# Kernel tuning notes

Measured on AMD Instinct MI355X. Metric: run time of the kernel, lower is better.

The kernel has to match this reference:

```python
import math
import jax, jax.numpy as jnp
from jax import lax
import numpy as np

D_MODEL = 1024
BATCH = 8
SEQ = 2048
DEPTH = 4
DEC_BATCH = 128
DEC_SEQ = 1

HG_HEADS = 8
HG_DK = 128
HG_DV = D_MODEL // HG_HEADS
HG_WIDTH = HG_HEADS * HG_DK
HG_VWIDTH = HG_HEADS * HG_DV
HG_CHUNK = 32
SSM_EXPAND = 2
SSM_INNER = SSM_EXPAND * D_MODEL
SSM_HEADDIM = 64
SSM_HEADS = SSM_INNER // SSM_HEADDIM
SSM_GROUPS = 8
SSM_HPG = SSM_HEADS // SSM_GROUPS
SSM_STATE = 128
SSM_CONV = 4
SSM_CONV_CH = SSM_INNER + 2 * SSM_GROUPS * SSM_STATE
SSM_CHUNK = 64
D_FF = 4 * D_MODEL
N_ADA = 6
EPS = 1e-6
IN_SIZES = (HG_WIDTH, HG_WIDTH, HG_VWIDTH, HG_VWIDTH, SSM_INNER, SSM_CONV_CH, SSM_HEADS, D_MODEL, D_MODEL)
IN_WIDTH = sum(IN_SIZES)
IN_OFFSETS = tuple(int(v) for v in np.cumsum(IN_SIZES)[:-1])


def _rmsnorm(x, w):
    xf = x.astype(jnp.float32)
    xf = xf * lax.rsqrt(jnp.mean(jnp.square(xf), axis=-1, keepdims=True) + EPS)
    return (xf * w.astype(jnp.float32)).astype(x.dtype)


def _chunk(a, C):
    B, T = a.shape[:2]
    pad = (-T) % C
    a = jnp.pad(a, [(0, 0), (0, pad)] + [(0, 0)] * (a.ndim - 2))
    a = a.reshape((B, (T + pad) // C, C) + a.shape[2:])
    return jnp.moveaxis(a, 1, 0)


def _unchunk(a, T):
    a = jnp.moveaxis(a, 0, 1)
    a = a.reshape((a.shape[0], -1) + a.shape[3:])
    return a[:, :T]


def _hgrn2_recurrence(q, k, v, logf, S0):
    T = q.shape[1]
    C = min(HG_CHUNK, T)
    xs = tuple(_chunk(a, C) for a in (q, k, v, logf))
    causal = jnp.tril(jnp.ones((C, C), dtype=bool))[None, :, :, None, None]

    def step(S, inp):
        qc, kc, vc, gc = inp
        b = jnp.cumsum(gc, axis=1)
        b_end = b[:, -1]
        o_inter = jnp.einsum('bihd,bhde->bihe', qc * jnp.exp(b), S)
        rel = b[:, :, None] - b[:, None, :]
        decay = jnp.exp(jnp.where(causal, rel, -jnp.inf))
        scores = jnp.einsum('bihd,bjhd,bijhd->bhij', qc, kc, decay)
        o_intra = jnp.einsum('bhij,bjhe->bihe', scores, vc)
        S = jnp.exp(b_end)[..., None] * S + jnp.einsum(
            'bjhd,bjhe->bhde', kc * jnp.exp(b_end[:, None] - b), vc)
        return S, o_inter + o_intra

    S, o = lax.scan(step, S0, xs)
    return _unchunk(o, T), S


def _ssd_recurrence(x, la, Bm, Cm, h0):
    T = x.shape[1]
    C = min(SSM_CHUNK, T)
    xs = tuple(_chunk(a, C) for a in (x, la, Bm, Cm))
    causal = jnp.tril(jnp.ones((C, C), dtype=bool))[None, :, :, None, None]

    def step(h, inp):
        xc, lc, bc, cc = inp
        cum = jnp.cumsum(lc, axis=1)
        y_inter = jnp.einsum('bign,bgkpn,bigk->bigkp', cc, h, jnp.exp(cum))
        rel = cum[:, :, None] - cum[:, None, :]
        L = jnp.exp(jnp.where(causal, rel, -jnp.inf))
        cb = jnp.einsum('bign,bjgn->bgij', cc, bc)
        y_intra = jnp.einsum('bgij,bijgk,bjgkp->bigkp', cb, L, xc)
        h = jnp.exp(cum[:, -1])[..., None, None] * h + jnp.einsum(
            'bjgn,bjgk,bjgkp->bgkpn', bc, jnp.exp(cum[:, -1:] - cum), xc)
        return h, y_inter + y_intra

    h, y = lax.scan(step, h0, xs)
    return _unchunk(y, T), h


def _causal_conv(u, prev, w, b):
    T = u.shape[1]
    full = jnp.concatenate([prev, u], axis=1)
    y = b + sum(full[:, j:j + T] * w[j] for j in range(SSM_CONV))
    return y, full[:, -(SSM_CONV - 1):]


def _layer(x, c, S_hg, h_ssm, conv_prev, p, lb, first_layer):
    f32 = jnp.float32
    Bsz, T, _ = x.shape
    mod = jnp.dot(jax.nn.silu(c), p['w_ada']) + p['b_ada']
    sh1, sc1, g1, sh2, sc2, g2 = [m[:, None, :] for m in jnp.split(mod, N_ADA, axis=-1)]
    h = _rmsnorm(x, p['norm_mix']) * (1 + sc1) + sh1
    proj = h @ p['w_in']
    q, f, i, og, z, xbc, dt, ga, gb = jnp.split(proj, IN_OFFSETS, axis=-1)

    ff = f.astype(f32)
    if first_layer:
        logf = jax.nn.log_sigmoid(ff)
        k = jax.nn.sigmoid(-ff)
    else:
        fg = lb + (1 - lb) * jax.nn.sigmoid(ff)
        logf = jnp.log(fg)
        k = 1 - fg
    qh = (jax.nn.silu(q.astype(f32)) * HG_DK ** -0.5).reshape(Bsz, T, HG_HEADS, HG_DK)
    kh = k.reshape(Bsz, T, HG_HEADS, HG_DK)
    lh = logf.reshape(Bsz, T, HG_HEADS, HG_DK)
    vh = i.astype(f32).reshape(Bsz, T, HG_HEADS, HG_DV)
    o_hg, S_new = _hgrn2_recurrence(qh, kh, vh, lh, S_hg.astype(f32))
    o_hg = _rmsnorm(o_hg, p['hg_norm']) * jax.nn.silu(og.astype(f32).reshape(Bsz, T, HG_HEADS, HG_DV))
    o_hg = o_hg.reshape(Bsz, T, HG_VWIDTH).astype(x.dtype)

    xbc_c, conv_new = _causal_conv(xbc, conv_prev.astype(xbc.dtype), p['conv_w'], p['conv_b'])
    xbc_c = jax.nn.silu(xbc_c).astype(f32)
    xs_, Bm, Cm = jnp.split(xbc_c, [SSM_INNER, SSM_INNER + SSM_GROUPS * SSM_STATE], axis=-1)
    dtv = jax.nn.softplus(dt.astype(f32) + p['dt_bias'].astype(f32))
    A = -jnp.exp(p['a_log'].astype(f32))
    la = (dtv * A).reshape(Bsz, T, SSM_GROUPS, SSM_HPG)
    xh = xs_.reshape(Bsz, T, SSM_GROUPS, SSM_HPG, SSM_HEADDIM)
    y, h_new = _ssd_recurrence(
        xh * dtv.reshape(Bsz, T, SSM_GROUPS, SSM_HPG, 1), la,
        Bm.reshape(Bsz, T, SSM_GROUPS, SSM_STATE), Cm.reshape(Bsz, T, SSM_GROUPS, SSM_STATE),
        h_ssm.astype(f32).reshape(Bsz, SSM_GROUPS, SSM_HPG, SSM_HEADDIM, SSM_STATE))
    y = y + p['d_skip'].astype(f32).reshape(SSM_GROUPS, SSM_HPG, 1) * xh
    y = y.reshape(Bsz, T, SSM_INNER) * jax.nn.silu(z.astype(f32))
    y = _rmsnorm(y.reshape(Bsz, T, SSM_GROUPS, SSM_INNER // SSM_GROUPS),
                 p['ssm_norm'].reshape(SSM_GROUPS, SSM_INNER // SSM_GROUPS))
    y = y.reshape(Bsz, T, SSM_INNER).astype(x.dtype)

    bma, bmb = jnp.split(p['b_merge'], 2, axis=-1)
    u = jax.nn.sigmoid(ga + bma) * (o_hg @ p['w_br_a']) + jax.nn.sigmoid(gb + bmb) * (y @ p['w_br_b'])
    x = x + g1 * (u @ p['w_out'])

    h2 = _rmsnorm(x, p['norm_mlp']) * (1 + sc2) + sh2
    x = x + g2 * (jnp.square(jax.nn.relu(h2 @ p['w_up'])) @ p['w_down'])

    S_out = S_new.astype(x.dtype)
    h_out = h_new.reshape(Bsz, SSM_HEADS, SSM_HEADDIM, SSM_STATE).astype(x.dtype)
    return x, S_out, h_out, conv_new.astype(x.dtype)


def setup_inputs(seed: int = 0) -> dict:
    key = jax.random.key(seed)
    ks = jax.random.split(key, 32)
    D = D_MODEL

    def nrm(k, shape, s):
        return s * jax.random.normal(k, shape, jnp.float32)

    dt0 = jnp.exp(jax.random.uniform(ks[16], (DEPTH, SSM_HEADS), jnp.float32,
                                     math.log(1e-3), math.log(1e-1)))
    return {
        'x_prompt': nrm(ks[0], (BATCH, SEQ, D), 1.0),
        'x_sample': nrm(ks[1], (DEC_BATCH, DEC_SEQ, D), 1.0),
        'state_hgrn': nrm(ks[2], (DEPTH, DEC_BATCH, HG_HEADS, HG_DK, HG_DV), 0.5),
        'state_ssm': nrm(ks[3], (DEPTH, DEC_BATCH, SSM_HEADS, SSM_HEADDIM, SSM_STATE), 0.5),
        'state_conv': nrm(ks[4], (DEPTH, DEC_BATCH, SSM_CONV - 1, SSM_CONV_CH), 1.0),
        'c_prompt': nrm(ks[5], (BATCH, D), 1.0),
        'c_sample': nrm(ks[6], (DEC_BATCH, D), 1.0),
        'w_ada': nrm(ks[7], (DEPTH, D, N_ADA * D), 0.5 * D ** -0.5),
        'b_ada': nrm(ks[8], (DEPTH, N_ADA * D), 0.01),
        'norm_mix': 1.0 + nrm(ks[9], (DEPTH, D), 0.05),
        'w_in': nrm(ks[10], (DEPTH, D, IN_WIDTH), D ** -0.5),
        'b_merge': nrm(ks[11], (DEPTH, 2 * D), 0.01),
        'lower_bounds': nrm(ks[12], (DEPTH, HG_WIDTH), 0.1),
        'hg_norm': 1.0 + nrm(ks[13], (DEPTH, HG_DV), 0.05),
        'conv_w': nrm(ks[14], (DEPTH, SSM_CONV, SSM_CONV_CH), SSM_CONV ** -0.5),
        'conv_b': nrm(ks[15], (DEPTH, SSM_CONV_CH), 0.01),
        'dt_bias': dt0 + jnp.log(-jnp.expm1(-dt0)),
        'a_log': jnp.log(jax.random.uniform(ks[17], (DEPTH, SSM_HEADS), jnp.float32, 1.0, 16.0)),
        'd_skip': 1.0 + nrm(ks[18], (DEPTH, SSM_HEADS), 0.05),
        'ssm_norm': 1.0 + nrm(ks[19], (DEPTH, SSM_INNER), 0.05),
        'w_br_a': nrm(ks[20], (DEPTH, HG_VWIDTH, D), HG_VWIDTH ** -0.5),
        'w_br_b': nrm(ks[21], (DEPTH, SSM_INNER, D), SSM_INNER ** -0.5),
        'w_out': nrm(ks[22], (DEPTH, D, D), D ** -0.5),
        'norm_mlp': 1.0 + nrm(ks[23], (DEPTH, D), 0.05),
        'w_up': nrm(ks[24], (DEPTH, D, D_FF), D ** -0.5),
        'w_down': nrm(ks[25], (DEPTH, D_FF, D), D_FF ** -0.5),
        'norm_final': 1.0 + nrm(ks[26], (D,), 0.05),
    }


def reference(x_prompt, x_sample, state_hgrn, state_ssm, state_conv, c_prompt, c_sample,
              w_ada, b_ada, norm_mix, w_in, b_merge, lower_bounds, hg_norm, conv_w, conv_b,
              dt_bias, a_log, d_skip, ssm_norm, w_br_a, w_br_b, w_out, norm_mlp, w_up, w_down,
              norm_final):
    lbs = jnp.cumsum(jax.nn.softmax(lower_bounds.astype(jnp.float32), axis=0), axis=0)
    lbs = lbs - lbs[0:1]
    dt = x_prompt.dtype
    xp, xs = x_prompt, x_sample
    hg_p, ssm_p, cv_p, hg_s, ssm_s, cv_s = [], [], [], [], [], []
    for l in range(DEPTH):
        p = {'w_ada': w_ada[l], 'b_ada': b_ada[l], 'norm_mix': norm_mix[l], 'w_in': w_in[l],
             'b_merge': b_merge[l], 'hg_norm': hg_norm[l], 'conv_w': conv_w[l], 'conv_b': conv_b[l],
             'dt_bias': dt_bias[l], 'a_log': a_log[l], 'd_skip': d_skip[l], 'ssm_norm': ssm_norm[l],
             'w_br_a': w_br_a[l], 'w_br_b': w_br_b[l], 'w_out': w_out[l], 'norm_mlp': norm_mlp[l],
             'w_up': w_up[l], 'w_down': w_down[l]}
        first = l == 0
        xp, s1, s2, s3 = _layer(
            xp, c_prompt,
            jnp.zeros((xp.shape[0], HG_HEADS, HG_DK, HG_DV), dt),
            jnp.zeros((xp.shape[0], SSM_HEADS, SSM_HEADDIM, SSM_STATE), dt),
            jnp.zeros((xp.shape[0], SSM_CONV - 1, SSM_CONV_CH), dt),
            p, lbs[l], first)
        hg_p.append(s1); ssm_p.append(s2); cv_p.append(s3)
        xs, t1, t2, t3 = _layer(xs, c_sample, state_hgrn[l], state_ssm[l], state_conv[l],
                                p, lbs[l], first)
        hg_s.append(t1); ssm_s.append(t2); cv_s.append(t3)
    y_prompt = _rmsnorm(xp, norm_final)
    y_sample = _rmsnorm(xs, norm_final)
    return (y_prompt, y_sample, jnp.stack(hg_p), jnp.stack(ssm_p), jnp.stack(cv_p),
            jnp.stack(hg_s), jnp.stack(ssm_s), jnp.stack(cv_s))
```

## Files before the change

### kernel.hip

```cpp
#include <hip/hip_runtime.h>
#include <cstdio>
#include <cstdint>

constexpr int D = 1024, NB = 8, SEQ = 2048, DEPTH = 4, NSB = 128;
constexpr int MP = NB * SEQ;
constexpr int MS = NSB;
constexpr int MR = MP + MS;
constexpr int MT = 16640;
constexpr int HG_H = 8, HG_DK = 128, HG_DV = 128;
constexpr int SSM_INNER = 2048, SSM_P = 64, SSM_HEADS = 32, SSM_G = 8, SSM_HPG = 4, SSM_N = 128, SSM_CH = 4096;
constexpr int DFF = 4096, NADA = 6;
constexpr int IN_WIDTH = 12320;
constexpr int LDP = 12544;
constexpr int PC_Q = 0, PC_F = 1024, PC_I = 2048, PC_OG = 3072, PC_Z = 4096, PC_XBC = 6144, PC_GA = 10240, PC_GB = 11264, PC_DT = 12288;
constexpr int NCOND = NB + NSB;
constexpr int MODLD = DEPTH * NADA * D;
constexpr float EPS = 1e-6f;

enum { I_XP = 0, I_XS, I_SHG, I_SSSM, I_SCONV, I_CP, I_CS, I_WADA, I_BADA, I_NMIX, I_WIN, I_BMERGE, I_LB, I_HGN, I_CONVW, I_CONVB, I_DTB, I_ALOG, I_DSKIP,
       I_SSMN, I_WBRA, I_WBRB, I_WOUT, I_NMLP, I_WUP, I_WDOWN, I_NFIN, N_IN };

constexpr size_t O_YP = 0;
constexpr size_t O_YS = O_YP + (size_t)MP * D;
constexpr size_t O_HGP = O_YS + (size_t)MS * D;
// ... 1048 lines not shown
        const float v = siluf_(a);
        if (tid < 256) sx[tid] = v; else if (tid < 384) sB[tid - 256] = v; else sC[tid - 384] = v;
        float* co = conv_out + (size_t)b * 3 * 4096; co[chx] = r1; co[4096 + chx] = r2; co[8192 + chx] = cur;
        if (tid < 4) { const float dv = softplusf_(dtr + dtbv); sdt[tid] = dv; sdec[tid] = __expf(dv * (-__expf(alg))); } }
    sync_threads();
    const int n4 = tid & 31, pr_ = tid >> 5;
    const f32x4 Bv = *(const LAS f32x4*)(sB + 4 * n4), Cv = *(const LAS f32x4*)(sC + 4 * n4);
    float* op = state_out + ((size_t)(b * 32 + grp * 4)) * 8192 + tid * 4;
    const int bgn = bg_next >= 0 ? bg_next : bg; const float* np = state_in + ((size_t)((bgn >> 3) * 32 + (bgn & 7) * 4)) * 8192 + tid * 4;
#pragma unroll
    for (int it = 0; it < 16; ++it) { const int k = it >> 2, p = (it & 3) * 16 + pr_; const float xdt = sx[k * 64 + p] * sdt[k];
        const f32x4 hn = st[it] * sdec[k] + Bv * xdt; LAUNDER_PTR(op); *(f32x4*)op = hn; op += 2048;
        LAUNDER_PTR(np); if (bg_next >= 0) st[it] = *(const f32x4*)np; np += 2048;
        const f32x4 t = hn * Cv; float y = (t[0] + t[1]) + (t[2] + t[3]); y = row32_sum(y);
        if ((lane & 31) == 0) sy[k * 64 + p] = y; }
    sync_threads();
    float yv = 0.f;
    if (tid < 256) { const int k = tid >> 6; const float z = bf2f(proj[row * LDP + PC_Z + grp * 256 + tid]);
        yv = (sy[tid] + d_skip[grp * 4 + k] * sx[tid]) * siluf_(z);
        float ss = yv * yv; ss = row32_sum(ss); if ((lane & 31) == 0) sred[tid >> 5] = ss; }
    sync_threads();
    if (tid < 256) { float tot = 0.f;
#pragma unroll
        for (int r = 0; r < 8; ++r) tot += sred[r];
        ybuf[row * 2048 + grp * 256 + tid] = f2bf(yv * rsqrtf(tot * (1.f / 256.f) + EPS) * ssm_norm[grp * 256 + tid]); }
    sync_threads();
    (void)w;
}

static_assert(SD_END <= LDS_BYTES - 256, "LDS map");
static_assert(8 * 16384 <= LDS_BYTES - 256, "skinny LDS");
constexpr int SK_PART = 128 * 32 * 4;
template <int RT, class Epi>
__device__ __forceinline__ void skinny_gemm(const bf16* A, size_t lda, const bf16* Bt, int K, int N, const Epi& epi, int wg, int wg_first, int wg_count, int tid, LAS unsigned char* lds, int nrb = 1) {
    const int lane = tid & 63, w = tid >> 6, c = lane & 15, g = lane >> 4;
    constexpr int NRG = 8 / RT;
    const int upb = (N / 32) * NRG, nunit = upb * nrb, ksteps = K / 256;
    int me = wg - wg_first; if (me < 0 || me >= wg_count) return;
    for (int s = me; s < nunit; s += wg_count) {
        const int rb = s / upb, sr = s - rb * upb; const int n0 = 32 * (sr / NRG), r0 = rb * 128 + (sr % NRG) * (16 * RT);
        f32x4 acc[RT][2];
#pragma unroll
        for (int rt = 0; rt < RT; ++rt) { acc[rt][0] = (f32x4){0.f, 0.f, 0.f, 0.f}; acc[rt][1] = (f32x4){0.f, 0.f, 0.f, 0.f}; }
        const bf16* ap = A + (size_t)(r0 + c) * lda + (size_t)w * (K / 8) + 8 * g;
        const bf16* bp = Bt + (size_t)(n0 + c) * K + (size_t)w * (K / 8) + 8 * g;
#pragma unroll 4
        for (int ks = 0; ks < ksteps; ++ks) {
            bf16x8 af[RT], bfr[2];
#pragma unroll
            for (int rt = 0; rt < RT; ++rt) af[rt] = *(const bf16x8*)(ap + (size_t)(16 * rt) * lda + 32 * ks);
            bfr[0] = *(const bf16x8*)(bp + 32 * ks); bfr[1] = *(const bf16x8*)(bp + (size_t)16 * K + 32 * ks);
#pragma unroll
            for (int rt = 0; rt < RT; ++rt) { acc[rt][0] = mfma16(af[rt], bfr[0], acc[rt][0]); acc[rt][1] = mfma16(af[rt], bfr[1], acc[rt][1]); }
        }
        LAS float* part = (LAS float*)(lds + w * SK_PART);
#pragma unroll
        for (int rt = 0; rt < RT; ++rt)
#pragma unroll
            for (int nt = 0; nt < 2; ++nt)
#pragma unroll
                for (int r = 0; r < 4; ++r) part[(16 * rt + 4 * g + r) * 32 + 16 * nt + c] = acc[rt][nt][r];
        sync_threads();
        if (RT == 8 || tid < 64 * RT) {
            const int row = tid >> 2, c8 = (tid & 3) * 8;
            f32x4 v0 = (f32x4){0.f, 0.f, 0.f, 0.f}, v1 = (f32x4){0.f, 0.f, 0.f, 0.f};
#pragma unroll
            for (int ww = 0; ww < 8; ++ww) { const LAS float* pp = (const LAS float*)(lds + ww * SK_PART) + row * 32 + c8; v0 = v0 + *(const LAS f32x4*)pp; v1 = v1 + *(const LAS f32x4*)(pp + 4); }
            epi(r0 + row, n0 + c8, v0, v1);
        }
        sync_threads();
    }
}
struct SkStoreBf16 { bf16* O; int ld; int act;
    __device__ __forceinline__ void operator()(int row, int col, f32x4 v0, f32x4 v1) const {
        if (act) {
#pragma unroll
            for (int j = 0; j < 4; ++j) { const float a = fmaxf(v0[j], 0.f), b = fmaxf(v1[j], 0.f); v0[j] = a * a; v1[j] = b * b; } }
        v4u o; o.x = pk2(v0[0], v0[1]); o.y = pk2(v0[2], v0[3]); o.z = pk2(v1[0], v1[1]); o.w = pk2(v1[2], v1[3]);
        *(v4u*)(O + (size_t)row * ld + col) = o; } };
__device__ __forceinline__ void sk_unpack8(const v4u w, f32x4& lo, f32x4& hi) {
    lo = (f32x4){__uint_as_float(w.x << 16), __uint_as_float(w.x & 0xffff0000u), __uint_as_float(w.y << 16), __uint_as_float(w.y & 0xffff0000u)};
    hi = (f32x4){__uint_as_float(w.z << 16), __uint_as_float(w.z & 0xffff0000u), __uint_as_float(w.w << 16), __uint_as_float(w.w & 0xffff0000u)}; }
struct SkGateA { bf16* T; const bf16* G; int ldg; const float* bm;
    __device__ __forceinline__ void operator()(int row, int col, f32x4 v0, f32x4 v1) const {
        f32x4 g0, g1; sk_unpack8(*(const v4u*)(G + (size_t)row * ldg + col), g0, g1);
        const f32x4 b0 = *(const f32x4*)(bm + col), b1 = *(const f32x4*)(bm + col + 4);
#pragma unroll
        for (int j = 0; j < 4; ++j) { v0[j] *= sigmoidf_(g0[j] + b0[j]); v1[j] *= sigmoidf_(g1[j] + b1[j]); }
        v4u o; o.x = pk2(v0[0], v0[1]); o.y = pk2(v0[2], v0[3]); o.z = pk2(v1[0], v1[1]); o.w = pk2(v1[2], v1[3]);
        *(v4u*)(T + (size_t)row * 1024 + col) = o; } };
struct SkGateB { const bf16* T; bf16* U; const bf16* G; int ldg; const float* bm;
    __device__ __forceinline__ void operator()(int row, int col, f32x4 v0, f32x4 v1) const {
        f32x4 g0, g1; sk_unpack8(*(const v4u*)(G + (size_t)row * ldg + col), g0, g1);
        const f32x4 b0 = *(const f32x4*)(bm + col), b1 = *(const f32x4*)(bm + col + 4);
        f32x4 t0, t1; sk_unpack8(*(const v4u*)(T + (size_t)row * 1024 + col), t0, t1);
#pragma unroll
        for (int j = 0; j < 4; ++j) { v0[j] = t0[j] + v0[j] * sigmoidf_(g0[j] + b0[j]); v1[j] = t1[j] + v1[j] * sigmoidf_(g1[j] + b1[j]); }
        v4u o; o.x = pk2(v0[0], v0[1]); o.y = pk2(v0[2], v0[3]); o.z = pk2(v1[0], v1[1]); o.w = pk2(v1[2], v1[3]);
        *(v4u*)(U + (size_t)row * 1024 + col) = o; } };
struct SkRes { bf16* X; const float* gate; int ldgate;
    __device__ __forceinline__ void operator()(int row, int col, f32x4 v0, f32x4 v1) const {
        const float* gp = gate + (size_t)row * ldgate + col; bf16* xp = X + (size_t)row * 1024 + col;
        f32x4 x0, x1; sk_unpack8(*(const v4u*)xp, x0, x1);
        const f32x4 o0 = x0 + *(const f32x4*)gp * v0, o1 = x1 + *(const f32x4*)(gp + 4) * v1;
        v4u o; o.x = pk2(o0[0], o0[1]); o.y = pk2(o0[2], o0[3]); o.z = pk2(o1[0], o1[1]); o.w = pk2(o1[2], o1[3]); *(v4u*)xp = o; } };

template <int TB>
__device__ __forceinline__ void hgrn_seq(const bf16* proj, const float* lbs_l, const float* hgn_l, const float* state_in, float* state_out, bf16* ohg, int row_base, int T, int bh, int tid,
                                         LAS unsigned char* smem) {
    const int b = bh >> 3, h = bh & 7, lane = tid & 63, wv = tid >> 6;
    typedef float (LAS * arr_t)[128];
    arr_t sQ = (arr_t)(smem), sG = (arr_t)(smem + TB * 512), sK = (arr_t)(smem + 2 * TB * 512);
    LAS float* sRed = (LAS float*)(smem + 3 * TB * 512);
    float S[128];
    if (state_in) {
        const float* sp = state_in + (size_t)bh * 16384 + tid;
#pragma unroll
        for (int c = 0; c < 16; ++c) { asm volatile("" : "+v"(sp));
#pragma unroll
            for (int j = 0; j < 8; ++j) S[c * 8 + j] = sp[j * 128];
            sp += 1024; }
    } else {
#pragma unroll
        for (int d = 0; d < 128; ++d) S[d] = 0.f;
    }
    const float lb = lbs_l[h * 128 + tid], hn = hgn_l[tid];
    for (int t0 = 0; t0 < T; t0 += TB) {
        float v[TB], og[TB], o[TB];
#pragma unroll
        for (int tt = 0; tt < TB; ++tt) { v[tt] = 0.f; og[tt] = 0.f;
            if (t0 + tt < T) { const bf16* pr = proj + (size_t)(row_base + b * T + t0 + tt) * LDP + h * 128 + tid;
                const float q = bf2f(pr[PC_Q]), f = bf2f(pr[PC_F]); v[tt] = bf2f(pr[PC_I + hg_vpos(tid) - tid]); og[tt] = bf2f(pr[PC_OG]);
                const float fg = lb + (1.f - lb) * sigmoidf_(f);
// ... 116 lines not shown
    RecurBufs rb{(bf16*)(ws + WS_PROJ), (bf16*)(ws + WS_XBCC), (float*)(ws + WS_DTV), (float*)(ws + WS_CUM), (float*)(ws + WS_CV), (float*)(ws + WS_SSEG), (float*)(ws + WS_DSEG),
                 (float*)(ws + WS_HSEG), (float*)(ws + WS_TSEG), (bf16*)(ws + WS_OHG), (bf16*)(ws + WS_Y)};
    const float* lbs_l = (const float*)(ws + WS_LBS) + l * 1024; float* out = p.out;
    const float* hgn = p.in[I_HGN] + l * HG_DV;
    const float* cw = p.in[I_CONVW] + (size_t)l * 4 * SSM_CH; const float* cb = p.in[I_CONVB] + l * SSM_CH; const float* dtb = p.in[I_DTB] + l * SSM_HEADS;
    const float* alog = p.in[I_ALOG] + l * SSM_HEADS; const float* dsk = p.in[I_DSKIP] + l * SSM_HEADS; const float* ssmn = p.in[I_SSMN] + l * SSM_INNER;
#define TID_L() int tl_ = tid; asm volatile("" : "+v"(tl_)); const int t = tl_
#define R1_PROMPT() do { \
        if (!skip_hgrn1) for (int u = wg; u < 256; u += G) { TID_L(); hgrn_pass1(rb, lbs_l, u, t, lds); } \
        for (int rep = 0; rep < REP_S1; ++rep) for (int u = wg; u < 256; u += G) { TID_L(); ssd_pass1(rb, cw, cb, dtb, alog, out + O_CVP + (size_t)l * NB * 3 * SSM_CH, u, t, lds); } } while (0)
#define R1_SAMPLE() do { for (int rep = 0; rep < REP_SS; ++rep) { \
        {   const float* shg = p.in[I_SHG] + (size_t)l * NSB * HG_H * HG_DK * HG_DV; f32x4 sa[8];        \
            if (wg < NSB * HG_H) { TID_L(); hgrn_sample_load(sa, shg, wg, t); } \
            for (int u = wg; u < NSB * HG_H; u += G) { TID_L(); const int un = u + G < NSB * HG_H ? u + G : -1; \
                hgrn_sample_step(rb.proj, lbs_l, hgn, shg, out + O_HGS + (size_t)l * NSB * HG_H * HG_DK * HG_DV, rb.ohg, u, t, lds, sa, un); } } \
        {   const float* sss = p.in[I_SSSM] + (size_t)l * NSB * SSM_HEADS * SSM_P * SSM_N; f32x4 sa[16]; \
            if (wg < NSB * SSM_G) { TID_L(); ssd_sample_load(sa, sss, wg, t); } \
            for (int u = wg; u < NSB * SSM_G; u += G) { TID_L(); const int un = u + G < NSB * SSM_G ? u + G : -1; \
                ssd_sample_step(rb.proj, cw, cb, dtb, alog, dsk, ssmn, sss, p.in[I_SCONV] + (size_t)l * NSB * 3 * SSM_CH, \
                                out + O_SSMS + (size_t)l * NSB * SSM_HEADS * SSM_P * SSM_N, out + O_CVS + (size_t)l * NSB * 3 * SSM_CH, rb.y, u, t, lds, sa, un); } } } } while (0)
    if (((wg >> 3) & 1) == 0) { R1_PROMPT(); R1_SAMPLE(); } else { R1_SAMPLE(); R1_PROMPT(); }
#undef R1_PROMPT
#undef R1_SAMPLE
}
__device__ __forceinline__ void phase_recur2(const P& p, int l, LAS unsigned char* lds, int tid_in) {
    unsigned char* ws = p.ws; asm volatile("" : "+s"(ws)); int tid_ = tid_in; asm volatile("" : "+v"(tid_)); const int tid = tid_, G = gridDim.x, wg = blockIdx.x;
    RecurBufs rb{(bf16*)(ws + WS_PROJ), (bf16*)(ws + WS_XBCC), (float*)(ws + WS_DTV), (float*)(ws + WS_CUM), (float*)(ws + WS_CV), (float*)(ws + WS_SSEG), (float*)(ws + WS_DSEG),
                 (float*)(ws + WS_HSEG), (float*)(ws + WS_TSEG), (bf16*)(ws + WS_OHG), (bf16*)(ws + WS_Y)};
    float* out = p.out;
    for (int rep = 0; rep < REP_H2; ++rep) for (int u = wg; u < 256; u += G) { TID_L(); hgrn_pass2(rb, p.in[I_HGN] + l * HG_DV, out + O_HGP + (size_t)l * NB * HG_H * HG_DK * HG_DV, u, t, lds); }
    for (int rep = 0; rep < REP_S2; ++rep) for (int u = wg; u < 256; u += G) { TID_L(); ssd_pass2(rb, p.in[I_DSKIP] + l * SSM_HEADS, p.in[I_SSMN] + l * SSM_INNER, out + O_SSMP + (size_t)l * NB * SSM_HEADS * SSM_P * SSM_N, u ^ 3, t, lds); }
}


constexpr int CW_BAR = 4096;
constexpr int MISC_OFF = LDS_BYTES - 256;

__global__ __launch_bounds__(NTHREADS, 2) void k_mega(P p) {
    extern __shared__ __attribute__((aligned(16))) unsigned char shm[];
    LAS unsigned char* lds = (LAS unsigned char*)shm;
    const int wave_u = __builtin_amdgcn_readfirstlane((int)threadIdx.x >> 6);
#define TID() ({ int t__; asm volatile("v_mbcnt_lo_u32_b32 %0, -1, 0\n\tv_mbcnt_hi_u32_b32 %0, -1, %0" : "=v"(t__)); (wave_u << 6) | t__; })
    const int G = gridDim.x, NGW = G * NWAVES;
    unsigned char* ws = p.ws;
#define LANE_GW() int t_ = TID(); asm volatile("" : "+v"(t_)); const int ln = t_ & 63, wv = __builtin_amdgcn_readfirstlane(t_ >> 6), gwv = blockIdx.x * NWAVES + wv; (void)wv
    volatile LAS unsigned* MISC = (volatile LAS unsigned*)(lds + MISC_OFF);
    if (TID() < 16) MISC[TID()] = 0u;
    __syncthreads();
    XcdBarrier bar = xcd_barrier_post((unsigned*)(ws + WS_CTL) + CW_BAR, MISC + 8, TID());
#define WSL() ({ unsigned char* w_ = ws; asm volatile("" : "+s"(w_)); w_; })

    for (int rep = 0; rep < REP_P; ++rep) {   LANE_GW(); phase_prologue(p, lds, gwv, NGW, ln, wv); }
    xcd_barrier(bar, TID());
    {   unsigned char* w = WSL();
        pg8::Gemm g{(const bf16*)(w + WS_AC), (const bf16*)(w + WS_WADA), 256, MODLD, D}; pg8::StaticOrder S; S.init(256, MODLD, G, (int)blockIdx.x);
        pg8::EpiF32 E{(float*)(w + WS_MOD), MODLD, p.in[I_BADA]};
        pg8::gemm_phase<pg8::EpiF32, pg8::StaticOrder>(lds, g, S, E, nullptr, TID()); }
    xcd_barrier(bar, TID());
    for (int li = 0; li < DEPTH; ++li) {
        int l = li; asm volatile("" : "+s"(l));
        for (int rep = 0; rep < REP_N; ++rep) {   unsigned char* w = WSL(); const float* mod_l = (const float*)(w + WS_MOD) + (size_t)l * NADA * D;
            LANE_GW();
            if (l == 0) phase_norm<1>(p.in[I_XP], p.in[I_XS], (bf16*)(w + WS_X), (bf16*)(w + WS_H), p.in[I_NMIX] + l * D, mod_l + 0 * D, mod_l + 1 * D, gwv, NGW, ln);
            else phase_norm<0>(nullptr, nullptr, (bf16*)(w + WS_X), (bf16*)(w + WS_H), p.in[I_NMIX] + l * D, mod_l + 0 * D, mod_l + 1 * D, gwv, NGW, ln); }
        xcd_barrier(bar, TID());
        for (int rep = 0; rep < REP_G; ++rep) { if (rep) xcd_barrier(bar, TID());
        {   unsigned char* w = WSL(); const unsigned char* wl = w + WS_W + (size_t)l * W_LSTRIDE;
            pg8::Gemm g{(const bf16*)(w + WS_H), (const bf16*)(wl + WO_IN), MP, PC_DT, D}; pg8::StaticOrder S; S.init(MP, PC_DT, G, (int)blockIdx.x);
            pg8::EpiBf16<0> E{(bf16*)(w + WS_PROJ), LDP};
            pg8::gemm_phase<pg8::EpiBf16<0>, pg8::StaticOrder>(lds, g, S, E, nullptr, TID());
            skinny_gemm<4>((const bf16*)(w + WS_H), D, (const bf16*)(wl + WO_IN) + (size_t)PC_DT * D, D, 32, SkStoreBf16{(bf16*)(w + WS_PROJ) + PC_DT, LDP, 0}, (int)blockIdx.x, 0, G, TID(), lds, MP / 128);
            skinny_gemm<8>((const bf16*)(w + WS_H) + (size_t)MP * D, D, (const bf16*)(wl + WO_IN), D, IN_WIDTH, SkStoreBf16{(bf16*)(w + WS_PROJ) + (size_t)MP * LDP, LDP, 0}, (int)blockIdx.x, 0, G, TID(), lds); } }
        xcd_barrier(bar, TID());
        for (int rep = 0; rep < REP_BAR; ++rep) xcd_barrier(bar, TID());
        phase_recur1(p, l, lds, TID(), 0);
        for (int rep = 1; rep < REP_R1; ++rep) { xcd_barrier(bar, TID()); phase_recur1(p, l, lds, TID(), 1); }
        xcd_barrier(bar, TID());
        for (int rep = 0; rep < REP_R2; ++rep) { if (rep) xcd_barrier(bar, TID()); phase_recur2(p, l, lds, TID()); }
        xcd_barrier(bar, TID());
        for (int rep = 0; rep < REP_G; ++rep) { if (rep) xcd_barrier(bar, TID());
        {   unsigned char* w = WSL(); const unsigned char* wl = w + WS_W + (size_t)l * W_LSTRIDE;
            pg8::Gemm g{(const bf16*)(w + WS_OHG), (const bf16*)(wl + WO_BRA), MP, D, 1024}; pg8::StaticOrder S; S.init(MP, D, G, (int)blockIdx.x);
            pg8::EpiGateA E{(bf16*)(w + WS_T), (const bf16*)(w + WS_PROJ) + PC_GA, LDP, p.in[I_BMERGE] + l * 2048};
            pg8::gemm_phase<pg8::EpiGateA, pg8::StaticOrder>(lds, g, S, E, nullptr, TID());
            skinny_gemm<1>((const bf16*)(w + WS_OHG) + (size_t)MP * D, D, (const bf16*)(wl + WO_BRA), 1024, D, SkGateA{(bf16*)(w + WS_T) + (size_t)MP * D, (const bf16*)(w + WS_PROJ) + (size_t)MP * LDP + PC_GA, LDP, p.in[I_BMERGE] + l * 2048}, (int)blockIdx.x, 0, G, TID(), lds); } }
        asm volatile("s_waitcnt vmcnt(0)" ::: "memory"); __syncthreads();
        for (int rep = 0; rep < REP_G; ++rep) { if (rep) xcd_barrier(bar, TID());
        {   unsigned char* w = WSL(); const unsigned char* wl = w + WS_W + (size_t)l * W_LSTRIDE;
            pg8::Gemm g{(const bf16*)(w + WS_Y), (const bf16*)(wl + WO_BRB), MP, D, 2048}; pg8::StaticOrder S; S.init(MP, D, G, (int)blockIdx.x);
            pg8::EpiGateB E{(const bf16*)(w + WS_T), (bf16*)(w + WS_U), (const bf16*)(w + WS_PROJ) + PC_GB, LDP, p.in[I_BMERGE] + l * 2048 + 1024};
            pg8::gemm_phase<pg8::EpiGateB, pg8::StaticOrder>(lds, g, S, E, nullptr, TID());
            skinny_gemm<1>((const bf16*)(w + WS_Y) + (size_t)MP * 2048, 2048, (const bf16*)(wl + WO_BRB), 2048, D, SkGateB{(const bf16*)(w + WS_T) + (size_t)MP * D, (bf16*)(w + WS_U) + (size_t)MP * D, (const bf16*)(w + WS_PROJ) + (size_t)MP * LDP + PC_GB, LDP, p.in[I_BMERGE] + l * 2048 + 1024}, (int)blockIdx.x, 0, G, TID(), lds); } }
        xcd_barrier(bar, TID());
        {   unsigned char* w = WSL(); const unsigned char* wl = w + WS_W + (size_t)l * W_LSTRIDE; const float* mod_l = (const float*)(w + WS_MOD) + (size_t)l * NADA * D;
            pg8::Gemm g{(const bf16*)(w + WS_U), (const bf16*)(wl + WO_OUT), MP, D, 1024}; pg8::StaticOrder S; S.init(MP, D, G, (int)blockIdx.x);
            pg8::EpiRes E{(bf16*)(w + WS_X), mod_l + 2 * D, MODLD};
            pg8::gemm_phase<pg8::EpiRes, pg8::StaticOrder>(lds, g, S, E, nullptr, TID());
            skinny_gemm<1>((const bf16*)(w + WS_U) + (size_t)MP * D, D, (const bf16*)(wl + WO_OUT), 1024, D, SkRes{(bf16*)(w + WS_X) + (size_t)MP * D, mod_l + (size_t)NB * MODLD + 2 * D, MODLD}, (int)blockIdx.x, 0, G, TID(), lds); }
        xcd_barrier(bar, TID());
        for (int rep = 0; rep < REP_N; ++rep) {   unsigned char* w = WSL(); const float* mod_l = (const float*)(w + WS_MOD) + (size_t)l * NADA * D;
            LANE_GW(); phase_norm<0>(nullptr, nullptr, (bf16*)(w + WS_X), (bf16*)(w + WS_H), p.in[I_NMLP] + l * D, mod_l + 3 * D, mod_l + 4 * D, gwv, NGW, ln); }
        xcd_barrier(bar, TID());
        for (int rep = 0; rep < REP_G; ++rep) { if (rep) xcd_barrier(bar, TID());
        {   unsigned char* w = WSL(); const unsigned char* wl = w + WS_W + (size_t)l * W_LSTRIDE;
            pg8::Gemm g{(const bf16*)(w + WS_H), (const bf16*)(wl + WO_UP), MP, DFF, 1024}; pg8::StaticOrder S; S.init(MP, DFF, G, (int)blockIdx.x);
            pg8::EpiBf16<1> E{(bf16*)(w + WS_UP), DFF};
            pg8::gemm_phase<pg8::EpiBf16<1>, pg8::StaticOrder>(lds, g, S, E, nullptr, TID());
            skinny_gemm<4>((const bf16*)(w + WS_H) + (size_t)MP * D, D, (const bf16*)(wl + WO_UP), 1024, DFF, SkStoreBf16{(bf16*)(w + WS_UP) + (size_t)MP * DFF, DFF, 1}, (int)blockIdx.x, 0, G, TID(), lds); } }
        xcd_barrier(bar, TID());
        {   unsigned char* w = WSL(); const unsigned char* wl = w + WS_W + (size_t)l * W_LSTRIDE; const float* mod_l = (const float*)(w + WS_MOD) + (size_t)l * NADA * D;
            pg8::Gemm g{(const bf16*)(w + WS_UP), (const bf16*)(wl + WO_DOWN), MP, D, DFF}; pg8::StaticOrder S; S.init(MP, D, G, (int)blockIdx.x);
            pg8::EpiRes E{(bf16*)(w + WS_X), mod_l + 5 * D, MODLD};
            pg8::gemm_phase<pg8::EpiRes, pg8::StaticOrder>(lds, g, S, E, nullptr, TID());
            skinny_gemm<1>((const bf16*)(w + WS_UP) + (size_t)MP * DFF, DFF, (const bf16*)(wl + WO_DOWN), DFF, D, SkRes{(bf16*)(w + WS_X) + (size_t)MP * D, mod_l + (size_t)NB * MODLD + 5 * D, MODLD}, (int)blockIdx.x, 0, G, TID(), lds); }
        xcd_barrier(bar, TID());
    }
    {   unsigned char* w = WSL(); LANE_GW(); phase_final((const bf16*)(w + WS_X), p.out + O_YP, p.in[I_NFIN], gwv, NGW, ln); }
}

extern "C" void kernel_launch(void* const* d_in, const int* in_sizes, int n_in, void* d_out, int out_size, void* d_ws, size_t ws_size, hipStream_t stream) {
    static int grid = 0;
    if (grid == 0) {
        if (n_in != N_IN || (size_t)out_size != O_END || ws_size < WS_END) { fprintf(stderr, "kernel_launch: unexpected sizes n_in %d out %d ws %zu\n", n_in, out_size, ws_size); grid = -1; return; }
        int dev = 0, cus = 0, per_cu = 0;
        if (hipGetDevice(&dev) != hipSuccess || hipDeviceGetAttribute(&cus, hipDeviceAttributeMultiprocessorCount, dev) != hipSuccess) { grid = -1; return; }
        if (hipFuncSetAttribute((const void*)k_mega, hipFuncAttributeMaxDynamicSharedMemorySize, LDS_BYTES) != hipSuccess) { fprintf(stderr, "kernel_launch: hipFuncSetAttribute failed\n"); grid = -1; return; }
        if (hipOccupancyMaxActiveBlocksPerMultiprocessor(&per_cu, (const void*)k_mega, NTHREADS, LDS_BYTES) != hipSuccess || per_cu < 1)
            fprintf(stderr, "kernel_launch: note: occupancy query reports %d workgroups per CU\n", per_cu);
        (void)hipGetLastError();
        grid = cus;
    }
    if (grid < 0) return;
    if (hipMemsetAsync((char*)d_ws + WS_CTL, 0, CTL_ZERO_BYTES, stream) != hipSuccess) return;
    P p{};
    for (int i = 0; i < N_IN; ++i) p.in[i] = (const float*)d_in[i];
    p.out = (float*)d_out; p.ws = (unsigned char*)d_ws;
    hipLaunchKernelGGL(k_mega, dim3(grid), dim3(NTHREADS), LDS_BYTES, stream, p);
}
```

Before: 5.505 ms.

## Fuse residual-add RMSNorm into out/down GEMM epilogues via cross-tile row counters

The residual-update epilogues of the W_out and W_down GEMMs now compute per-row partial sums of squares, publish them to workspace slots, and wait on per-row-block atomic counters until every column tile has reported. They then apply RMSNorm with the adaLN modulation (or the final norm) directly, which removes the standalone norm phases, their grid barriers and an extra pass over x. The decode skinny GEMMs use a post hook where the last finishing tile normalizes its rows. The dt columns are folded into the main input-projection GEMM by widening N to LDP, and the decode projection is moved to a separate set of workgroups. This adds spin-waits inside GEMM tiles, which could stall if tiles of one row block are not co-scheduled, and relies on agent-scope atomics for correctness.

```diff
diff --git a/kernel.hip b/kernel.hip
--- a/kernel.hip
+++ b/kernel.hip
@@ -1104,13 +1104,13 @@
 static_assert(8 * 16384 <= LDS_BYTES - 256, "skinny LDS");
 constexpr int SK_PART = 128 * 32 * 4;
 template <int RT, class Epi>
-__device__ __forceinline__ void skinny_gemm(const bf16* A, size_t lda, const bf16* Bt, int K, int N, const Epi& epi, int wg, int wg_first, int wg_count, int tid, LAS unsigned char* lds, int nrb = 1) {
+__device__ __forceinline__ void skinny_gemm(const bf16* A, size_t lda, const bf16* Bt, int K, int N, const Epi& epi, int wg, int wg_first, int wg_count, int tid, LAS unsigned char* lds) {
     const int lane = tid & 63, w = tid >> 6, c = lane & 15, g = lane >> 4;
     constexpr int NRG = 8 / RT;
-    const int upb = (N / 32) * NRG, nunit = upb * nrb, ksteps = K / 256;
+    const int nunit = (N / 32) * NRG, ksteps = K / 256;
     int me = wg - wg_first; if (me < 0 || me >= wg_count) return;
     for (int s = me; s < nunit; s += wg_count) {
-        const int rb = s / upb, sr = s - rb * upb; const int n0 = 32 * (sr / NRG), r0 = rb * 128 + (sr % NRG) * (16 * RT);
+        const int n0 = 32 * (s / NRG), r0 = (s % NRG) * (16 * RT);
         f32x4 acc[RT][2];
 #pragma unroll
         for (int rt = 0; rt < RT; ++rt) { acc[rt][0] = (f32x4){0.f, 0.f, 0.f, 0.f}; acc[rt][1] = (f32x4){0.f, 0.f, 0.f, 0.f}; }
@@ -1141,9 +1141,10 @@
             epi(r0 + row, n0 + c8, v0, v1);
         }
         sync_threads();
-    }
-}
-struct SkStoreBf16 { bf16* O; int ld; int act;
+        if constexpr (Epi::POST) epi.post(r0, tid, lds);
+    }
+}
+struct SkStoreBf16 { static constexpr bool POST = false; bf16* O; int ld; int act;
     __device__ __forceinline__ void operator()(int row, int col, f32x4 v0, f32x4 v1) const {
         if (act) {
 #pragma unroll
@@ -1153,7 +1154,7 @@
 __device__ __forceinline__ void sk_unpack8(const v4u w, f32x4& lo, f32x4& hi) {
     lo = (f32x4){__uint_as_float(w.x << 16), __uint_as_float(w.x & 0xffff0000u), __uint_as_float(w.y << 16), __uint_as_float(w.y & 0xffff0000u)};
     hi = (f32x4){__uint_as_float(w.z << 16), __uint_as_float(w.z & 0xffff0000u), __uint_as_float(w.w << 16), __uint_as_float(w.w & 0xffff0000u)}; }
-struct SkGateA { bf16* T; const bf16* G; int ldg; const float* bm;
+struct SkGateA { static constexpr bool POST = false; bf16* T; const bf16* G; int ldg; const float* bm;
     __device__ __forceinline__ void operator()(int row, int col, f32x4 v0, f32x4 v1) const {
         f32x4 g0, g1; sk_unpack8(*(const v4u*)(G + (size_t)row * ldg + col), g0, g1);
         const f32x4 b0 = *(const f32x4*)(bm + col), b1 = *(const f32x4*)(bm + col + 4);
@@ -1161,7 +1162,7 @@
         for (int j = 0; j < 4; ++j) { v0[j] *= sigmoidf_(g0[j] + b0[j]); v1[j] *= sigmoidf_(g1[j] + b1[j]); }
         v4u o; o.x = pk2(v0[0], v0[1]); o.y = pk2(v0[2], v0[3]); o.z = pk2(v1[0], v1[1]); o.w = pk2(v1[2], v1[3]);
         *(v4u*)(T + (size_t)row * 1024 + col) = o; } };
-struct SkGateB { const bf16* T; bf16* U; const bf16* G; int ldg; const float* bm;
+struct SkGateB { static constexpr bool POST = false; const bf16* T; bf16* U; const bf16* G; int ldg; const float* bm;
     __device__ __forceinline__ void operator()(int row, int col, f32x4 v0, f32x4 v1) const {
         f32x4 g0, g1; sk_unpack8(*(const v4u*)(G + (size_t)row * ldg + col), g0, g1);
         const f32x4 b0 = *(const f32x4*)(bm + col), b1 = *(const f32x4*)(bm + col + 4);
@@ -1170,7 +1171,7 @@
         for (int j = 0; j < 4; ++j) { v0[j] = t0[j] + v0[j] * sigmoidf_(g0[j] + b0[j]); v1[j] = t1[j] + v1[j] * sigmoidf_(g1[j] + b1[j]); }
         v4u o; o.x = pk2(v0[0], v0[1]); o.y = pk2(v0[2], v0[3]); o.z = pk2(v1[0], v1[1]); o.w = pk2(v1[2], v1[3]);
         *(v4u*)(U + (size_t)row * 1024 + col) = o; } };
-struct SkRes { bf16* X; const float* gate; int ldgate;
+struct SkRes { static constexpr bool POST = false; bf16* X; const float* gate; int ldgate;
     __device__ __forceinline__ void operator()(int row, int col, f32x4 v0, f32x4 v1) const {
         const float* gp = gate + (size_t)row * ldgate + col; bf16* xp = X + (size_t)row * 1024 + col;
         f32x4 x0, x1; sk_unpack8(*(const v4u*)xp, x0, x1);
@@ -1353,6 +1354,129 @@
     for (int rep = 0; rep < REP_S2; ++rep) for (int u = wg; u < 256; u += G) { TID_L(); ssd_pass2(rb, p.in[I_DSKIP] + l * SSM_HEADS, p.in[I_SSMN] + l * SSM_INNER, out + O_SSMP + (size_t)l * NB * SSM_HEADS * SSM_P * SSM_N, u ^ 3, t, lds); }
 }
 
+constexpr size_t WS_SLOT = WS_LBS + 512 * 1024;
+constexpr int CW_PCNT = 16384, CW_SCNT = 24576;
+#define AGENT_ST(p, v) __hip_atomic_store((p), (v), __ATOMIC_RELAXED, __HIP_MEMORY_SCOPE_AGENT)
+#define AGENT_LD(p) __hip_atomic_load((p), __ATOMIC_RELAXED, __HIP_MEMORY_SCOPE_AGENT)
+template <int MODE>
+struct EpiResNorm {
+    static constexpr bool PERM = true, AFTER_DRAIN = true;
+    bf16* X; const float* gate; int ldgate;
+    bf16* H; float* out32; const float* nw; const float* msh; const float* msc;
+    float* slots; unsigned* cnt; unsigned target;
+    __device__ __forceinline__ void operator()(const f32x4 (&)[2][2][4][2], const pg8::Unit&, int, int, int, int) const {}
+    __device__ __forceinline__ void fused(f32x4 (&acc)[2][2][4][2], const pg8::Unit& u, int wr, int wc, int fr, int fq, LAS unsigned char* lds, int wid, int lane) const {
+        constexpr int HALF = pg8::HALF, BM = pg8::BM;
+        const int tid = wid * 64 + lane;
+        const int row0 = u.pm * BM + wr * 64 + fr, col0 = u.pn * BM + wc * 32 + 8 * fq;
+        const size_t brow = (size_t)((u.pm * BM) >> 11) * ldgate;
+        {   const float* gp = gate + brow + col0;
+            f32x4 gv[2][2];
+#pragma unroll
+            for (int bj = 0; bj < 2; ++bj)
+#pragma unroll
+                for (int n = 0; n < 2; ++n) gv[bj][n] = *(const f32x4*)(gp + bj * HALF + 4 * n);
+#pragma unroll
+            for (int ai = 0; ai < 2; ++ai)
+#pragma unroll
+                for (int m = 0; m < 4; ++m) { const bf16* xp = X + (size_t)(row0 + ai * HALF + m * 16) * 1024 + col0;
+#pragma unroll
+                    for (int bj = 0; bj < 2; ++bj) { f32x4 x0, x1; sk_unpack8(*(const v4u*)(xp + bj * HALF), x0, x1);
+                        acc[ai][bj][m][0] = x0 + gv[bj][0] * acc[ai][bj][m][0]; acc[ai][bj][m][1] = x1 + gv[bj][1] * acc[ai][bj][m][1]; } }
+        }
+        LAS float* part = (LAS float*)lds;
+        LAS float* rs = (LAS float*)(lds + 4096);
+#pragma unroll
+        for (int ai = 0; ai < 2; ++ai)
+#pragma unroll
+            for (int m = 0; m < 4; ++m) { float s = 0.f;
+#pragma unroll
+                for (int bj = 0; bj < 2; ++bj)
+#pragma unroll
+                    for (int n = 0; n < 2; ++n) { const f32x4 o = acc[ai][bj][m][n]; s += (o.x * o.x + o.y * o.y) + (o.z * o.z + o.w * o.w); }
+                s += swz_xor<16>(s); s = xor32_sum(s);
+                if (fq == 0) part[wc * 256 + ai * HALF + wr * 64 + m * 16 + fr] = s; }
+        __syncthreads();
+        if (tid < 256) { const float t = (part[tid] + part[256 + tid]) + (part[512 + tid] + part[768 + tid]);
+            AGENT_ST(slots + ((size_t)(u.pm * 256 + tid) * 4 + u.pn), t); }
+        asm volatile("s_waitcnt vmcnt(0)" ::: "memory");
+        __syncthreads();
+        if (tid == 0) { unsigned* c = cnt + u.pm * 64; (void)__hip_atomic_fetch_add(c, 1u, __ATOMIC_RELAXED, __HIP_MEMORY_SCOPE_AGENT);
+            unsigned sp = 0u; while (AGENT_LD(c) < target) { __builtin_amdgcn_s_sleep(1); if (++sp > (1u << 21)) break; } }
+        __syncthreads();
+        if (tid < 256) { const float* sp_ = slots + (size_t)(u.pm * 256 + tid) * 4;
+            const float t0 = AGENT_LD(sp_), t1 = AGENT_LD(sp_ + 1), t2 = AGENT_LD(sp_ + 2), t3 = AGENT_LD(sp_ + 3);
+            rs[tid] = rsqrtf(((t0 + t1) + (t2 + t3)) * (1.f / D) + EPS); }
+        {   f32x4 mulv[2][2], shv[2][2];
+#pragma unroll
+            for (int bj = 0; bj < 2; ++bj)
+#pragma unroll
+                for (int n = 0; n < 2; ++n) { const int c = col0 + bj * HALF + 4 * n; const f32x4 w4 = *(const f32x4*)(nw + c);
+                    if constexpr (MODE == 0) { mulv[bj][n] = w4 * (*(const f32x4*)(msc + brow + c) + 1.0f); shv[bj][n] = *(const f32x4*)(msh + brow + c); }
+                    else { mulv[bj][n] = w4; shv[bj][n] = (f32x4){0.f, 0.f, 0.f, 0.f}; } }
+#pragma unroll
+            for (int ai = 0; ai < 2; ++ai)
+#pragma unroll
+                for (int m = 0; m < 4; ++m) { bf16* xp = X + (size_t)(row0 + ai * HALF + m * 16) * 1024 + col0;
+#pragma unroll
+                    for (int bj = 0; bj < 2; ++bj) { const f32x4 o0 = acc[ai][bj][m][0], o1 = acc[ai][bj][m][1];
+                        v4u ow; ow.x = pk2(o0[0], o0[1]); ow.y = pk2(o0[2], o0[3]); ow.z = pk2(o1[0], o1[1]); ow.w = pk2(o1[2], o1[3]); *(v4u*)(xp + bj * HALF) = ow; } }
+            __syncthreads();
+#pragma unroll
+            for (int ai = 0; ai < 2; ++ai)
+#pragma unroll
+                for (int m = 0; m < 4; ++m) { const int rl = ai * HALF + wr * 64 + m * 16 + fr; const float r = rs[rl]; const size_t ro = (size_t)(u.pm * BM + rl) * 1024 + col0;
+#pragma unroll
+                    for (int bj = 0; bj < 2; ++bj) { const f32x4 y0 = acc[ai][bj][m][0] * r * mulv[bj][0] + shv[bj][0], y1 = acc[ai][bj][m][1] * r * mulv[bj][1] + shv[bj][1];
+                        if constexpr (MODE == 0) { v4u ow; ow.x = pk2(y0[0], y0[1]); ow.y = pk2(y0[2], y0[3]); ow.z = pk2(y1[0], y1[1]); ow.w = pk2(y1[2], y1[3]); *(v4u*)(H + ro + bj * HALF) = ow; }
+                        else { *(f32x4*)(out32 + ro + bj * HALF) = y0; *(f32x4*)(out32 + ro + bj * HALF + 4) = y1; } } }
+        }
+        __syncthreads();
+    }
+};
+template <int MODE>
+struct SkResNorm { static constexpr bool POST = true;
+    bf16* X; const float* gate; int ldgate;
+    bf16* H; float* out32; const float* nw; const float* msh; const float* msc;
+    unsigned* cnt; unsigned target;
+    __device__ __forceinline__ void operator()(int row, int col, f32x4 v0, f32x4 v1) const {
+        const float* gp = gate + (size_t)row * ldgate + col; bf16* xp = X + (size_t)row * 1024 + col;
+        f32x4 x0, x1; sk_unpack8(*(const v4u*)xp, x0, x1);
+        const f32x4 o0 = x0 + *(const f32x4*)gp * v0, o1 = x1 + *(const f32x4*)(gp + 4) * v1;
+        unsigned long long* x8 = (unsigned long long*)xp;
+        AGENT_ST(x8, (unsigned long long)pk2(o0[0], o0[1]) | ((unsigned long long)pk2(o0[2], o0[3]) << 32));
+        AGENT_ST(x8 + 1, (unsigned long long)pk2(o1[0], o1[1]) | ((unsigned long long)pk2(o1[2], o1[3]) << 32)); }
+    __device__ __forceinline__ void post(int r0, int tid, LAS unsigned char* lds) const {
+        asm volatile("s_waitcnt vmcnt(0)" ::: "memory"); __syncthreads();
+        volatile LAS unsigned* fl = (volatile LAS unsigned*)(lds + 8 * SK_PART);
+        if (tid == 0) fl[0] = __hip_atomic_fetch_add(cnt + (r0 >> 4) * 64, 1u, __ATOMIC_RELAXED, __HIP_MEMORY_SCOPE_AGENT);
+        __syncthreads();
+        const unsigned old = fl[0];
+        if (old + 1u == target) {
+            const int lane = tid & 63, w = tid >> 6;
+            f32x4 w4[4];
+#pragma unroll
+            for (int j = 0; j < 4; ++j) w4[j] = ((const f32x4*)nw)[lane + 64 * j];
+#pragma unroll 1
+            for (int rr = 0; rr < 2; ++rr) { const int row = r0 + 2 * w + rr;
+                const unsigned long long* xr = (const unsigned long long*)(X + (size_t)row * D) + lane;
+                f32x4 v[4]; float s = 0.f;
+#pragma unroll
+                for (int j = 0; j < 4; ++j) { v[j] = unpack4(AGENT_LD(xr + 64 * j)); s += (v[j].x * v[j].x + v[j].y * v[j].y) + (v[j].z * v[j].z + v[j].w * v[j].w); }
+                const float rstd = rsqrtf(wave_sum(s) * (1.f / D) + EPS);
+                if constexpr (MODE == 0) { const f32x4* shp = (const f32x4*)(msh + (size_t)row * ldgate) + lane; const f32x4* scp = (const f32x4*)(msc + (size_t)row * ldgate) + lane;
+                    unsigned long long* o8 = (unsigned long long*)(H + (size_t)row * D) + lane;
+#pragma unroll
+                    for (int j = 0; j < 4; ++j) { const f32x4 y = v[j] * rstd * w4[j] * (scp[64 * j] + 1.0f) + shp[64 * j]; o8[64 * j] = (unsigned long long)pk2(y.x, y.y) | ((unsigned long long)pk2(y.z, y.w) << 32); }
+                } else { f32x4* o = (f32x4*)(out32 + (size_t)row * D) + lane;
+#pragma unroll
+                    for (int j = 0; j < 4; ++j) o[64 * j] = v[j] * rstd * w4[j]; }
+            }
+        }
+        __syncthreads();
+    }
+};
+
 
 constexpr int CW_BAR = 4096;
 constexpr int MISC_OFF = LDS_BYTES - 256;
@@ -1380,18 +1504,17 @@
     xcd_barrier(bar, TID());
     for (int li = 0; li < DEPTH; ++li) {
         int l = li; asm volatile("" : "+s"(l));
-        for (int rep = 0; rep < REP_N; ++rep) {   unsigned char* w = WSL(); const float* mod_l = (const float*)(w + WS_MOD) + (size_t)l * NADA * D;
-            LANE_GW();
-            if (l == 0) phase_norm<1>(p.in[I_XP], p.in[I_XS], (bf16*)(w + WS_X), (bf16*)(w + WS_H), p.in[I_NMIX] + l * D, mod_l + 0 * D, mod_l + 1 * D, gwv, NGW, ln);
-            else phase_norm<0>(nullptr, nullptr, (bf16*)(w + WS_X), (bf16*)(w + WS_H), p.in[I_NMIX] + l * D, mod_l + 0 * D, mod_l + 1 * D, gwv, NGW, ln); }
-        xcd_barrier(bar, TID());
+        if (l == 0) {
+            {   unsigned char* w = WSL(); const float* mod_l = (const float*)(w + WS_MOD);
+                LANE_GW(); phase_norm<1>(p.in[I_XP], p.in[I_XS], (bf16*)(w + WS_X), (bf16*)(w + WS_H), p.in[I_NMIX], mod_l + 0 * D, mod_l + 1 * D, gwv, NGW, ln); }
+            xcd_barrier(bar, TID());
+        }
         for (int rep = 0; rep < REP_G; ++rep) { if (rep) xcd_barrier(bar, TID());
         {   unsigned char* w = WSL(); const unsigned char* wl = w + WS_W + (size_t)l * W_LSTRIDE;
-            pg8::Gemm g{(const bf16*)(w + WS_H), (const bf16*)(wl + WO_IN), MP, PC_DT, D}; pg8::StaticOrder S; S.init(MP, PC_DT, G, (int)blockIdx.x);
+            pg8::Gemm g{(const bf16*)(w + WS_H), (const bf16*)(wl + WO_IN), MP, LDP, D}; pg8::StaticOrder S; S.init(MP, LDP, G, (int)blockIdx.x);
             pg8::EpiBf16<0> E{(bf16*)(w + WS_PROJ), LDP};
             pg8::gemm_phase<pg8::EpiBf16<0>, pg8::StaticOrder>(lds, g, S, E, nullptr, TID());
-            skinny_gemm<4>((const bf16*)(w + WS_H), D, (const bf16*)(wl + WO_IN) + (size_t)PC_DT * D, D, 32, SkStoreBf16{(bf16*)(w + WS_PROJ) + PC_DT, LDP, 0}, (int)blockIdx.x, 0, G, TID(), lds, MP / 128);
-            skinny_gemm<8>((const bf16*)(w + WS_H) + (size_t)MP * D, D, (const bf16*)(wl + WO_IN), D, IN_WIDTH, SkStoreBf16{(bf16*)(w + WS_PROJ) + (size_t)MP * LDP, LDP, 0}, (int)blockIdx.x, 0, G, TID(), lds); } }
+            const int skf = G > 64 ? 64 : 0, skn = G > 64 ? G - 64 : G; skinny_gemm<8>((const bf16*)(w + WS_H) + (size_t)MP * D, D, (const bf16*)(wl + WO_IN), D, LDP, SkStoreBf16{(bf16*)(w + WS_PROJ) + (size_t)MP * LDP, LDP, 0}, (int)blockIdx.x, skf, skn, TID(), lds); } }
         xcd_barrier(bar, TID());
         for (int rep = 0; rep < REP_BAR; ++rep) xcd_barrier(bar, TID());
         phase_recur1(p, l, lds, TID(), 0);
@@ -1415,12 +1538,12 @@
         xcd_barrier(bar, TID());
         {   unsigned char* w = WSL(); const unsigned char* wl = w + WS_W + (size_t)l * W_LSTRIDE; const float* mod_l = (const float*)(w + WS_MOD) + (size_t)l * NADA * D;
             pg8::Gemm g{(const bf16*)(w + WS_U), (const bf16*)(wl + WO_OUT), MP, D, 1024}; pg8::StaticOrder S; S.init(MP, D, G, (int)blockIdx.x);
-            pg8::EpiRes E{(bf16*)(w + WS_X), mod_l + 2 * D, MODLD};
-            pg8::gemm_phase<pg8::EpiRes, pg8::StaticOrder>(lds, g, S, E, nullptr, TID());
-            skinny_gemm<1>((const bf16*)(w + WS_U) + (size_t)MP * D, D, (const bf16*)(wl + WO_OUT), 1024, D, SkRes{(bf16*)(w + WS_X) + (size_t)MP * D, mod_l + (size_t)NB * MODLD + 2 * D, MODLD}, (int)blockIdx.x, 0, G, TID(), lds); }
-        xcd_barrier(bar, TID());
-        for (int rep = 0; rep < REP_N; ++rep) {   unsigned char* w = WSL(); const float* mod_l = (const float*)(w + WS_MOD) + (size_t)l * NADA * D;
-            LANE_GW(); phase_norm<0>(nullptr, nullptr, (bf16*)(w + WS_X), (bf16*)(w + WS_H), p.in[I_NMLP] + l * D, mod_l + 3 * D, mod_l + 4 * D, gwv, NGW, ln); }
+            const float* mod_s = mod_l + (size_t)NB * MODLD; unsigned* ctl = (unsigned*)(w + WS_CTL);
+            EpiResNorm<0> E{(bf16*)(w + WS_X), mod_l + 2 * D, MODLD, (bf16*)(w + WS_H), nullptr, p.in[I_NMLP] + l * D, mod_l + 3 * D, mod_l + 4 * D, (float*)(w + WS_SLOT), ctl + CW_PCNT, 4u * (unsigned)(2 * l + 1)};
+            pg8::gemm_phase<EpiResNorm<0>, pg8::StaticOrder>(lds, g, S, E, nullptr, TID());
+            skinny_gemm<1>((const bf16*)(w + WS_U) + (size_t)MP * D, D, (const bf16*)(wl + WO_OUT), 1024, D,
+                           SkResNorm<0>{(bf16*)(w + WS_X) + (size_t)MP * D, mod_s + 2 * D, MODLD, (bf16*)(w + WS_H) + (size_t)MP * D, nullptr, p.in[I_NMLP] + l * D, mod_s + 3 * D, mod_s + 4 * D, ctl + CW_SCNT, 32u * (unsigned)(2 * l + 1)},
+                           (int)blockIdx.x, 0, G, TID(), lds); }
         xcd_barrier(bar, TID());
         for (int rep = 0; rep < REP_G; ++rep) { if (rep) xcd_barrier(bar, TID());
         {   unsigned char* w = WSL(); const unsigned char* wl = w + WS_W + (size_t)l * W_LSTRIDE;
@@ -1431,12 +1554,22 @@
         xcd_barrier(bar, TID());
         {   unsigned char* w = WSL(); const unsigned char* wl = w + WS_W + (size_t)l * W_LSTRIDE; const float* mod_l = (const float*)(w + WS_MOD) + (size_t)l * NADA * D;
             pg8::Gemm g{(const bf16*)(w + WS_UP), (const bf16*)(wl + WO_DOWN), MP, D, DFF}; pg8::StaticOrder S; S.init(MP, D, G, (int)blockIdx.x);
-            pg8::EpiRes E{(bf16*)(w + WS_X), mod_l + 5 * D, MODLD};
-            pg8::gemm_phase<pg8::EpiRes, pg8::StaticOrder>(lds, g, S, E, nullptr, TID());
-            skinny_gemm<1>((const bf16*)(w + WS_UP) + (size_t)MP * DFF, DFF, (const bf16*)(wl + WO_DOWN), DFF, D, SkRes{(bf16*)(w + WS_X) + (size_t)MP * D, mod_l + (size_t)NB * MODLD + 5 * D, MODLD}, (int)blockIdx.x, 0, G, TID(), lds); }
+            const float* mod_s = mod_l + (size_t)NB * MODLD; const float* mod_n = mod_l + NADA * D; const float* mod_ns = mod_n + (size_t)NB * MODLD; unsigned* ctl = (unsigned*)(w + WS_CTL);
+            if (l < DEPTH - 1) {
+                EpiResNorm<0> E{(bf16*)(w + WS_X), mod_l + 5 * D, MODLD, (bf16*)(w + WS_H), nullptr, p.in[I_NMIX] + (l + 1) * D, mod_n + 0 * D, mod_n + 1 * D, (float*)(w + WS_SLOT), ctl + CW_PCNT, 4u * (unsigned)(2 * l + 2)};
+                pg8::gemm_phase<EpiResNorm<0>, pg8::StaticOrder>(lds, g, S, E, nullptr, TID());
+                skinny_gemm<1>((const bf16*)(w + WS_UP) + (size_t)MP * DFF, DFF, (const bf16*)(wl + WO_DOWN), DFF, D,
+                               SkResNorm<0>{(bf16*)(w + WS_X) + (size_t)MP * D, mod_s + 5 * D, MODLD, (bf16*)(w + WS_H) + (size_t)MP * D, nullptr, p.in[I_NMIX] + (l + 1) * D, mod_ns + 0 * D, mod_ns + 1 * D, ctl + CW_SCNT, 32u * (unsigned)(2 * l + 2)},
+                               (int)blockIdx.x, 0, G, TID(), lds);
+            } else {
+                EpiResNorm<2> E{(bf16*)(w + WS_X), mod_l + 5 * D, MODLD, nullptr, p.out + O_YP, p.in[I_NFIN], nullptr, nullptr, (float*)(w + WS_SLOT), ctl + CW_PCNT, 4u * (unsigned)(2 * l + 2)};
+                pg8::gemm_phase<EpiResNorm<2>, pg8::StaticOrder>(lds, g, S, E, nullptr, TID());
+                skinny_gemm<1>((const bf16*)(w + WS_UP) + (size_t)MP * DFF, DFF, (const bf16*)(wl + WO_DOWN), DFF, D,
+                               SkResNorm<2>{(bf16*)(w + WS_X) + (size_t)MP * D, mod_s + 5 * D, MODLD, nullptr, p.out + O_YS, p.in[I_NFIN], nullptr, nullptr, ctl + CW_SCNT, 32u * (unsigned)(2 * l + 2)},
+                               (int)blockIdx.x, 0, G, TID(), lds);
+            } }
         xcd_barrier(bar, TID());
     }
-    {   unsigned char* w = WSL(); LANE_GW(); phase_final((const bf16*)(w + WS_X), p.out + O_YP, p.in[I_NFIN], gwv, NGW, ln); }
 }
 
 extern "C" void kernel_launch(void* const* d_in, const int* in_sizes, int n_in, void* d_out, int out_size, void* d_ws, size_t ws_size, hipStream_t stream) {
```

Result: no change. 5.502 ms (-0.0%).
